# Optimization experiments

Hardware: AMD Instinct MI355X
Metric: run time of the kernel (lower is better)

## Reference

```python
import jax, jax.numpy as jnp
from jax import lax
import numpy as np

D_MODEL = 1024
BATCH = 2
SEQ = 8192
DEPTH = 1
DEC_BATCH = 8
DEC_SEQ = 32
PAST_LEN = 4096

CHUNK = 64
Q_BLOCK = 128
H_A = 8
NOPE = 64
ROPE = 32
DV = 64
Q_RANK = 384
KV_RANK = 256
ROPE_BASE = 10000.0
H_B = 8
D_HB = 64
D_FF = 2816
CONV_W = 3
EPS = 1e-6
NEG = -1e30
MLA_SCALE = (NOPE + ROPE) ** -0.5
SB_SCALE = D_HB ** -0.5
IN_SPLITS = [int(v) for v in np.cumsum([Q_RANK, KV_RANK, ROPE, H_B * D_HB, H_B * D_HB, H_B * D_HB, D_MODEL])]
N_IN = Q_RANK + KV_RANK + ROPE + 3 * H_B * D_HB + 2 * D_MODEL


def rms_norm(x, g):
    xf = x.astype(jnp.float32)
    y = xf * lax.rsqrt(jnp.mean(xf * xf, axis=-1, keepdims=True) + EPS)
    return (y * g.astype(jnp.float32)).astype(x.dtype)


def rope_tables(pos, dtype):
    inv = ROPE_BASE ** (-jnp.arange(0, ROPE, 2, dtype=jnp.float32) / ROPE)
    ang = pos.astype(jnp.float32)[:, None] * inv[None, :]
    return jnp.cos(ang).astype(dtype), jnp.sin(ang).astype(dtype)


def apply_rope(x, cos, sin):
    x1, x2 = x[..., :ROPE // 2], x[..., ROPE // 2:]
    return jnp.concatenate([x1 * cos - x2 * sin, x2 * cos + x1 * sin], axis=-1)


def mixer_inputs(h, pos, w_in, g_q_lat, w_uq, g_kv_lat):
    B, T, _ = h.shape
    p = h @ w_in
    q_lat, c_kv, k_r, q_b, k_b, v_b, g_a, g_b = jnp.split(p, IN_SPLITS, axis=-1)
    q = (rms_norm(q_lat, g_q_lat) @ w_uq).reshape(B, T, H_A, NOPE + ROPE)
    cos, sin = rope_tables(pos, h.dtype)
    q_nope = q[..., :NOPE]
    q_rope = apply_rope(q[..., NOPE:], cos[:, None, :], sin[:, None, :])
    k_rope = apply_rope(k_r, cos, sin)
    c_kv = rms_norm(c_kv, g_kv_lat)
    shp = (B, T, H_B, D_HB)
    return (q_nope, q_rope, c_kv, k_rope, q_b.reshape(shp), k_b.reshape(shp), v_b.reshape(shp),
            jax.nn.sigmoid(g_a), jax.nn.sigmoid(g_b))


def expand_latent(c_kv, w_uk, w_uv):
    B, S, _ = c_kv.shape
    return (c_kv @ w_uk).reshape(B, S, H_A, NOPE), (c_kv @ w_uv).reshape(B, S, H_A, DV)


def mla_attend(q_nope, q_rope, qpos, k_nope, k_rope, v, kpos):
    s = (jnp.einsum('bqhd,bshd->bhqs', q_nope, k_nope)
         + jnp.einsum('bqhr,bsr->bhqs', q_rope, k_rope)).astype(jnp.float32) * MLA_SCALE
    mask = (kpos[None, :] // CHUNK) <= (qpos[:, None] // CHUNK)
    p = jax.nn.softmax(jnp.where(mask, s, NEG), axis=-1)
    return jnp.einsum('bhqs,bshd->bqhd', p.astype(v.dtype), v)


def sb_attend(q, qpos, k, v, kpos):
    z = jnp.einsum('bqhd,bshd->bhqs', q, k).astype(jnp.float32) * SB_SCALE
    mask = kpos[None, :] < qpos[:, None]
    sp = jnp.where(mask, jax.nn.softplus(z), 0.0)
    later = lax.cumsum(sp, axis=3, reverse=True) - sp
    a = jnp.where(mask, jnp.exp(jax.nn.log_sigmoid(z) - later), 0.0)
    return jnp.einsum('bhqs,bshd->bqhd', a.astype(v.dtype), v)


def sweep_query_blocks(attend, qs, qpos, kvs, kpos):
    B, T = qs[0].shape[:2]
    nb = T // Q_BLOCK
    qs_b = tuple(jnp.moveaxis(q.reshape((B, nb, Q_BLOCK) + q.shape[2:]), 1, 0) for q in qs)
    qpos_b = qpos.reshape(nb, Q_BLOCK)

    def body(args):
        return attend(*args[:-1], args[-1], *kvs, kpos)

    out = lax.map(body, qs_b + (qpos_b,))
    return jnp.moveaxis(out, 0, 1).reshape((B, T) + out.shape[3:])


def conv_ffn(h, conv_state, w_up, conv_w, conv_b, w_down):
    T = h.shape[1]
    u = h @ w_up
    u_ext = jnp.concatenate([conv_state, u], axis=1)
    y = conv_b
    for i in range(CONV_W):
        y = y + conv_w[i] * u_ext[:, i:i + T]
    a, b = jnp.split(y, 2, axis=-1)
    return (jax.nn.gelu(a, approximate=True) * b) @ w_down, u_ext[:, T:]


def encoder_layer(x, c, pos, past, w_ada, b_ada, g_pre_mix, g_post_mix, g_pre_ffn, g_post_ffn,
                  w_in, g_q_lat, w_uq, g_kv_lat, w_uk, w_uv, w_proj_a, w_proj_b, w_out,
                  w_up, conv_w, conv_b, w_down):
    B, T, _ = x.shape
    ada = jax.nn.silu(c) @ w_ada + b_ada
    sh1, sc1, gt1, sh2, sc2, gt2 = [a[:, None, :] for a in jnp.split(ada, 6, axis=-1)]
    h = rms_norm(x, g_pre_mix) * (1 + sc1) + sh1
    q_nope, q_rope, c_kv, k_rope, q_b, k_b, v_b, g_a, g_b = mixer_inputs(h, pos, w_in, g_q_lat, w_uq, g_kv_lat)
    if past is None:
        k_nope, v_a = expand_latent(c_kv, w_uk, w_uv)
        o_a = sweep_query_blocks(mla_attend, (q_nope, q_rope), pos, (k_nope, k_rope, v_a), pos)
        o_b = sweep_query_blocks(sb_attend, (q_b,), pos, (k_b, v_b), pos)
        conv_state = jnp.zeros((B, CONV_W - 1, 2 * D_FF), x.dtype)
    else:
        past_ckv, past_krope, past_k, past_v, conv_state = past
        kpos = jnp.arange(past_ckv.shape[1] + T, dtype=jnp.int32)
        k_nope, v_a = expand_latent(jnp.concatenate([past_ckv, c_kv], axis=1), w_uk, w_uv)
        o_a = mla_attend(q_nope, q_rope, pos, k_nope, jnp.concatenate([past_krope, k_rope], axis=1), v_a, kpos)
        o_b = sb_attend(q_b, pos, jnp.concatenate([past_k, k_b], axis=1),
                        jnp.concatenate([past_v, v_b], axis=1), kpos)
    merged = (g_a * (o_a.reshape(B, T, H_A * DV) @ w_proj_a)
              + g_b * (o_b.reshape(B, T, H_B * D_HB) @ w_proj_b))
    x = x + gt1 * rms_norm(merged @ w_out, g_post_mix)
    h2 = rms_norm(x, g_pre_ffn) * (1 + sc2) + sh2
    f, new_conv = conv_ffn(h2, conv_state, w_up, conv_w, conv_b, w_down)
    x = x + gt2 * rms_norm(f, g_post_ffn)
    return x, (c_kv, k_rope, k_b, v_b, new_conv)


def setup_inputs(seed: int = 0) -> dict:
    key = jax.random.key(seed)
    ks = iter(jax.random.split(key, 40))
    nrm = lambda shape, s=1.0: jax.random.normal(next(ks), shape, jnp.float32) * s
    gain = lambda n: 1.0 + nrm((DEPTH, n), 0.05)
    L = DEPTH
    return {
        "x_prompt": nrm((BATCH, SEQ, D_MODEL)),
        "x_sample": nrm((DEC_BATCH, DEC_SEQ, D_MODEL)),
        "cache_mla_ckv": nrm((L, DEC_BATCH, PAST_LEN, KV_RANK)),
        "cache_mla_krope": nrm((L, DEC_BATCH, PAST_LEN, ROPE)),
        "cache_sb_k": nrm((L, DEC_BATCH, PAST_LEN, H_B, D_HB)),
        "cache_sb_v": nrm((L, DEC_BATCH, PAST_LEN, H_B, D_HB)),
        "state_ffn_conv": nrm((L, DEC_BATCH, CONV_W - 1, 2 * D_FF)),
        "c_prompt": nrm((BATCH, D_MODEL)),
        "c_sample": nrm((DEC_BATCH, D_MODEL)),
        "w_ada": nrm((L, D_MODEL, 6 * D_MODEL), D_MODEL ** -0.5),
        "b_ada": nrm((L, 6 * D_MODEL), 0.01),
        "g_pre_mix": gain(D_MODEL),
        "g_post_mix": gain(D_MODEL),
        "g_pre_ffn": gain(D_MODEL),
        "g_post_ffn": gain(D_MODEL),
        "w_in": nrm((L, D_MODEL, N_IN), D_MODEL ** -0.5),
        "g_q_lat": gain(Q_RANK),
        "w_uq": nrm((L, Q_RANK, H_A * (NOPE + ROPE)), Q_RANK ** -0.5),
        "g_kv_lat": gain(KV_RANK),
        "w_uk": nrm((L, KV_RANK, H_A * NOPE), KV_RANK ** -0.5),
        "w_uv": nrm((L, KV_RANK, H_A * DV), KV_RANK ** -0.5),
        "w_proj_a": nrm((L, H_A * DV, D_MODEL), (H_A * DV) ** -0.5),
        "w_proj_b": nrm((L, H_B * D_HB, D_MODEL), (H_B * D_HB) ** -0.5),
        "w_out": nrm((L, D_MODEL, D_MODEL), D_MODEL ** -0.5),
        "w_up": nrm((L, D_MODEL, 2 * D_FF), D_MODEL ** -0.5),
        "conv_w": nrm((L, CONV_W, 2 * D_FF), CONV_W ** -0.5),
        "conv_b": nrm((L, 2 * D_FF), 0.01),
        "w_down": nrm((L, D_FF, D_MODEL), D_FF ** -0.5),
    }


def reference(x_prompt, x_sample, cache_mla_ckv, cache_mla_krope, cache_sb_k, cache_sb_v, state_ffn_conv,
              c_prompt, c_sample, w_ada, b_ada, g_pre_mix, g_post_mix, g_pre_ffn, g_post_ffn,
              w_in, g_q_lat, w_uq, g_kv_lat, w_uk, w_uv, w_proj_a, w_proj_b, w_out,
              w_up, conv_w, conv_b, w_down):
    past_len = cache_mla_ckv.shape[2]
    pos_p = jnp.arange(x_prompt.shape[1], dtype=jnp.int32)
    pos_s = past_len + jnp.arange(x_sample.shape[1], dtype=jnp.int32)
    xp, xs = x_prompt, x_sample
    st_p = [[] for _ in range(5)]
    st_s = [[] for _ in range(5)]
    for l in range(DEPTH):
        w = (w_ada[l], b_ada[l], g_pre_mix[l], g_post_mix[l], g_pre_ffn[l], g_post_ffn[l],
             w_in[l], g_q_lat[l], w_uq[l], g_kv_lat[l], w_uk[l], w_uv[l], w_proj_a[l], w_proj_b[l], w_out[l],
             w_up[l], conv_w[l], conv_b[l], w_down[l])
        xp, sp = encoder_layer(xp, c_prompt, pos_p, None, *w)
        past = (cache_mla_ckv[l], cache_mla_krope[l], cache_sb_k[l], cache_sb_v[l], state_ffn_conv[l])
        xs, ss = encoder_layer(xs, c_sample, pos_s, past, *w)
        for i in range(5):
            st_p[i].append(sp[i])
            st_s[i].append(ss[i])
    p_ckv, p_kr, p_k, p_v, p_conv = [jnp.stack(a, axis=0) for a in st_p]
    s_ckv, s_kr, s_k, s_v, s_conv = [jnp.stack(a, axis=0) for a in st_s]
    return (xp, xs, p_ckv, p_kr, p_k, p_v, p_conv, s_ckv, s_kr, s_k, s_v, s_conv)
```

## Files before the change

### kernel.hip

```cpp
#include <hip/hip_runtime.h>
#include <hip/hip_cooperative_groups.h>
#include <stdint.h>
#include <stdio.h>
#include <string.h>
namespace cg = cooperative_groups;

typedef unsigned short bf16_t;
typedef short bf16x8 __attribute__((ext_vector_type(8)));
typedef short s16x4 __attribute__((ext_vector_type(4)));
typedef float f32x2 __attribute__((ext_vector_type(2)));
typedef float f32x4 __attribute__((ext_vector_type(4)));
typedef float f32x16 __attribute__((ext_vector_type(16)));
typedef unsigned u32x2 __attribute__((ext_vector_type(2)));
typedef unsigned u32x4 __attribute__((ext_vector_type(4)));
typedef __bf16 bf2_t __attribute__((ext_vector_type(2)));
#define DI __device__ __forceinline__

constexpr int DM = 1024, TP = 8192, MP = 16384, MS = 256, MT = 16640, PAST = 4096, SKEYS = 4128, SKP = 4160;
constexpr int KVROWS = MP + 8 * SKEYS;
constexpr int KVROWS_PAD = KVROWS + 64;
constexpr int DFF = 2816, DFF2 = 5632;
constexpr float EPS = 1e-6f;
constexpr float LOG2E = 1.4426950408889634f, LN2 = 0.6931471805599453f;
constexpr int NTHREADS = 512;
// ... 243 lines not shown
                    const int qi = fr & 3, row4 = row - qi;
                    bf16_t* vt; int ldv;
                    if (row4 < MP) { vt = P->vaT_p + (long)(row4 >> 13) * 512 * TP + (row4 & (TP - 1)); ldv = TP; }
                    else { const int r = row4 - MP, b = r / SKEYS; vt = P->vaT_s + (long)b * 512 * SKP + (r - b * SKEYS); ldv = SKP; }
#pragma unroll
                    EPI_COLS { const int c = cbase - 512 + bj * 128 + n * 16; const f32x4 vtr = quad_transpose(acc[ai][bj][m][n], qi);
                        if (row4 < KVROWS) store_bf4(vt + (long)(c + qi) * ldv, vtr); }
                } }
        } break;
        case E_PROJA: case E_PROJB: {
            const int goff = d.epi == E_PROJA ? 0 : 1024;
#pragma unroll
            EPI_ROWS { const int row = rbase + ai * 128 + m * 16;
#pragma unroll
                EPI_COLS { const int c = cbase + bj * 128 + n * 16; const u32x2 gw = *(const u32x2*)(P->gates + (long)row * 2048 + goff + c);
                    f32x4 gv = {bf_lo(gw.x), bf_hi(gw.x), bf_lo(gw.y), bf_hi(gw.y)}; f32x4 v = acc[ai][bj][m][n] * gv;
                    bf16_t* dst = P->merged + (long)row * 1024 + c;
                    if (d.epi == E_PROJB) { const u32x2 pw = *(const u32x2*)dst; f32x4 pv = {bf_lo(pw.x), bf_hi(pw.x), bf_lo(pw.y), bf_hi(pw.y)}; v += pv; }
                    store_bf4(dst, v); } }
        } break;
        case E_PLAIN: {
#pragma unroll
            EPI_ROWS { const int row = rbase + ai * 128 + m * 16;
#pragma unroll
                EPI_COLS store_bf4(d.C + (long)row * d.ldc + (cbase + bj * 128 + n * 16), acc[ai][bj][m][n]); }
        } break;
        case E_UP: {
            const int jc0 = pn * 128 + wc * 32 + fq * 4;
            if (pm != 64) {
                const int tq_ = otid(), arr = tq_ >> 6, c2 = (tq_ & 63) * 2, hfb = arr >> 2, kk = arr & 3;
                const float* src = (kk < 3 ? P->conv_w + kk * DFF2 : P->conv_b) + hfb * DFF + pn * 128 + c2;
                *(f32x2*)(xp + arr * 128 + c2) = *(const f32x2*)src;
                WAIT_L(0); BAR; asm volatile("" ::: "memory");
            }
            if (pm == 64) {
#pragma unroll
                EPI_ROWS { const int row = rbase + ai * 128 + m * 16, r = row - MP, t = r & 31;
                    float* cf = t >= 30 ? P->out + O_CONV_S + (long)((r >> 5) * 2 + (t - 30)) * DFF2 : nullptr;
#pragma unroll
                    EPI_COLS { const int c = (bj ? DFF : 0) + jc0 + n * 16; store_bf4(P->u + (long)r * DFF2 + c, acc[ai][bj][m][n]); if (cf) *(f32x4*)(cf + c) = acc[ai][bj][m][n]; } }
            } else {
#pragma unroll
                for (int ai = 0; ai < 2; ++ai)
#pragma unroll
                    for (int n = 0; n < 2; ++n) {
                        const int ca = jc0 + n * 16;
                        f32x4 pa1 = {0.f, 0.f, 0.f, 0.f}, pa2 = pa1, pb1 = pa1, pb2 = pa1;
#pragma unroll
                        for (int m = 0; m < 4; ++m) {
                            const int row = rbase + ai * 128 + m * 16;
                            const f32x4 va = acc[ai][0][m][n], vb = acc[ai][1][m][n];
                            const f32x4 ra1 = ror1_4(va), ra2 = ror2_4(va), rb1 = ror1_4(vb), rb2 = ror2_4(vb);
                            const f32x4 p1a = fr >= 1 ? ra1 : pa1, p2a = fr >= 2 ? ra2 : pa2, p1b = fr >= 1 ? rb1 : pb1, p2b = fr >= 2 ? rb2 : pb2;
                            const float* wl = xp + (ca - pn * 128);
                            f32x4 ya = *(const f32x4*)(wl + 3 * 128) + *(const f32x4*)(wl) * p2a; ya += *(const f32x4*)(wl + 128) * p1a; ya += *(const f32x4*)(wl + 2 * 128) * va;
                            f32x4 yb = *(const f32x4*)(wl + 7 * 128) + *(const f32x4*)(wl + 4 * 128) * p2b; yb += *(const f32x4*)(wl + 5 * 128) * p1b; yb += *(const f32x4*)(wl + 6 * 128) * vb;
                            const f32x4 g4 = {gelu_tanh(ya[0]) * yb[0], gelu_tanh(ya[1]) * yb[1], gelu_tanh(ya[2]) * yb[2], gelu_tanh(ya[3]) * yb[3]};
                            if (!(m == 0 && fr < 2)) store_bf4(P->g + (long)row * DFF + ca, g4);
                            const int blk = row >> 6;
                            if (m == 0 && fr < 2) { bf16_t* up = P->ub + (long)(blk * 4 + 2 + fr) * DFF2 + ca; store_bf4(up, va); store_bf4(up + DFF, vb); }
                            if (m == 3 && fr >= 14) { bf16_t* up = P->ub + (long)(blk * 4 + (fr - 14)) * DFF2 + ca; store_bf4(up, va); store_bf4(up + DFF, vb);
                                const int t = row & (TP - 1);
                                if (t >= TP - 2) { float* cf = P->out + O_CONV_P + (long)((row >> 13) * 2 + (t - (TP - 2))) * DFF2 + ca; *(f32x4*)cf = va; *(f32x4*)(cf + DFF) = vb; } }
                            pa1 = ra1; pa2 = ra2; pb1 = rb1; pb2 = rb2;
                            asm volatile("" ::: "memory");
                        }
                    }
            }
        } break;
        }
        }
        if (!has_next) break;
        ZERO_ACC;
        u = un; cA = nA; cB = nB; ++kun;
        if (wr == 1) BAR;
    }
    WAIT_V(0);
    BAR;
}

#define MFMA32(a, b, c) __builtin_amdgcn_mfma_f32_32x32x16_bf16((a), (b), (c), 0, 0, 0)
template <int KIND, int KSTEPS  >
DI void gemm_small(KP P, const bf16_t* A, int lda, const bf16_t* Bt, int ldb, int N, bf16_t* C, int ldc, char* lds) {
    const int tid = otid(), lane = tid & 63, w = tid >> 6, r = lane & 31, hh = lane >> 5, G = ogrid();
    const int ntask = 8 * (N >> 5);
    float* part = (float*)lds;
    for (int task = obid(); task < ntask; task += G) {
        const int cb = (task & 7) + 8 * (task >> 6), rb = (task >> 3) & 7, row0 = MP + rb * 32, col0 = cb * 32;
#pragma unroll
        for (int pass = 0; pass < (KIND == 2 ? 2 : 1); ++pass) {
            const bf16_t* ap = A + pass * 512 + (long)(row0 + r) * lda + w * (KSTEPS * 16) + 8 * hh;
            const bf16_t* bp = (pass ? P->WpbT : Bt) + (long)(col0 + r) * ldb + w * (KSTEPS * 16) + 8 * hh;
            f32x16 acc;
#pragma unroll
            for (int i = 0; i < 16; ++i) acc[i] = 0.f;
            constexpr int UN = KSTEPS > 11 ? 11 : KSTEPS;
#pragma unroll 1
            for (int s0 = 0; s0 < KSTEPS; s0 += UN) {
                bf16x8 af[UN], bf[UN];
#pragma unroll
                for (int s = 0; s < UN; ++s) { af[s] = *(const bf16x8*)(ap + (s0 + s) * 16); bf[s] = *(const bf16x8*)(bp + (s0 + s) * 16); }
#pragma unroll
                for (int s = 0; s < UN; ++s) acc = MFMA32(bf[s], af[s], acc);
            }
            float* pp = part + ((pass * 8 + w) * 32 + r) * 32 + 4 * hh;
#pragma unroll
            for (int g = 0; g < 4; ++g) *(f32x4*)(pp + 8 * g) = (f32x4){acc[4 * g], acc[4 * g + 1], acc[4 * g + 2], acc[4 * g + 3]};
        }
        __syncthreads();
        {
            const int e = tid * 2, rr = e >> 5, cc = e & 31;
            f32x2 s1 = {0.f, 0.f}, s2 = {0.f, 0.f};
#pragma unroll
            for (int ww = 0; ww < 8; ++ww) { s1 += *(const f32x2*)(part + (ww * 32 + rr) * 32 + cc); if (KIND == 2) s2 += *(const f32x2*)(part + ((8 + ww) * 32 + rr) * 32 + cc); }
            const long row = row0 + rr; const int col = col0 + cc;
            if (KIND == 1) { s1[0] = sigmoidf_(s1[0]); s1[1] = sigmoidf_(s1[1]); }
            if (KIND == 2) { const unsigned ga = *(const unsigned*)(P->gates + row * 2048 + col), gb = *(const unsigned*)(P->gates + row * 2048 + 1024 + col);
                s1[0] = s1[0] * bf_lo(ga) + s2[0] * bf_lo(gb); s1[1] = s1[1] * bf_hi(ga) + s2[1] * bf_hi(gb); }
            *(unsigned*)(C + row * ldc + col) = pk2(s1[0], s1[1]);
        }
        __syncthreads();
    }
}

DI int crow(int i, int h) { return (i & 3) + 8 * (i >> 2) + 4 * h; }

template <int MODE>
DI void attn_unit(KP P, char* lds, bool sample, int b, int h, int ublk) {
    constexpr int DQK = MODE == 0 ? 96 : 64, KS = DQK * 2 + 16, VS = 144, NS = DQK / 16;
    constexpr int KBYTES = 64 * KS, BUF = KBYTES + 64 * VS;
    const int tid = otid(), w = tid >> 6, lane = tid & 63, ql = lane & 31, hh = lane >> 5;
    const int kvrow0 = sample ? MP + b * SKEYS : b * TP;
    const int qrow0 = sample ? MP + b * 32 : b * TP + ublk * 256;
    const int ntiles = sample ? 65 : 4 * (ublk + 1);
    const int t0 = sample ? 0 : ublk * 256 + w * 32, tq = t0 + ql;
    int klim, wmax, wmin;
    if (MODE == 0) { if (sample) { klim = wmax = wmin = SKEYS; } else { klim = ((tq >> 6) + 1) << 6; wmax = (((t0 + 31) >> 6) + 1) << 6; wmin = ((t0 >> 6) + 1) << 6; } }
    else { if (sample) { klim = PAST + tq; wmax = PAST + 31; wmin = PAST; } else { klim = tq; wmax = t0 + 31; wmin = t0; } }
    const bool wactive = sample ? (w == 0) : true;
    const bf16_t* Kp; const bf16_t* Qp; const bf16_t* VT; int ldq; long ldv;
    if (MODE == 0) { Kp = P->kva + (long)kvrow0 * 512 + h * 64; Qp = P->q + (long)qrow0 * 768 + h * 96; ldq = 768;
        VT = sample ? P->vaT_s + (long)(b * 512 + h * 64) * SKP : P->vaT_p + (long)(b * 512 + h * 64) * TP; }
    else { Kp = P->kb + (long)kvrow0 * 512 + h * 64; Qp = P->qb + (long)qrow0 * 512 + h * 64; ldq = 512;
        VT = sample ? P->vbT_s + (long)(b * 512 + h * 64) * SKP : P->vbT_p + (long)(b * 512 + h * 64) * TP; }
    ldv = sample ? SKP : TP;
    const bf16_t* Kr = P->krope + (long)kvrow0 * 32;

    bf16x8 qf[NS];
    if (wactive) {
        const bf16_t* qp = Qp + (long)(w * 32 + ql) * ldq + 8 * hh;
#pragma unroll
        for (int s = 0; s < NS; ++s) qf[s] = *(const bf16x8*)(qp + 16 * s);
    } else {
#pragma unroll
        for (int s = 0; s < NS; ++s) qf[s] = (bf16x8){0, 0, 0, 0, 0, 0, 0, 0};
    }
    f32x16 O0, O1;
#pragma unroll
    for (int i = 0; i < 16; ++i) { O0[i] = 0.f; O1[i] = 0.f; }
    float mrun = -INFINITY, lrun = 0.f, carry = 0.f;
    bool wdone = !wactive;
    volatile int* flags = (volatile int*)(lds + 65536 + 64);

    u32x4 rk0, rk1, rv;
    const int krow_s = tid >> 3, kc_s = tid & 7, rrow_s = tid >> 2, rc_s = tid & 3;
    const bool f32path = (MODE == 1) && sample;
    const float* Kf = P->c_sbk + ((long)b * PAST * 512 + h * 64); const float* Vf = P->c_sbv + ((long)b * PAST * 512 + h * 64);
    auto load_tile = [&](int kt) {
        if (f32path && kt < 64) {
            const float* kp_ = Kf + (long)(kt * 64 + krow_s) * 512 + kc_s * 8; const float* vp_ = Vf + (long)(kt * 64 + krow_s) * 512 + kc_s * 8;
            const f32x4 a0 = *(const f32x4*)kp_, a1 = *(const f32x4*)(kp_ + 4), c0 = *(const f32x4*)vp_, c1 = *(const f32x4*)(vp_ + 4);
            rk0.x = pk2(a0[0], a0[1]); rk0.y = pk2(a0[2], a0[3]); rk0.z = pk2(a1[0], a1[1]); rk0.w = pk2(a1[2], a1[3]);
            rv.x = pk2(c0[0], c0[1]); rv.y = pk2(c0[2], c0[3]); rv.z = pk2(c1[0], c1[1]); rv.w = pk2(c1[2], c1[3]);
            return;
        }
        rk0 = *(const u32x4*)(Kp + (long)(kt * 64 + krow_s) * 512 + kc_s * 8);
        if (MODE == 0 && tid < 256) rk1 = *(const u32x4*)(Kr + (long)(kt * 64 + rrow_s) * 32 + rc_s * 8);
        rv = *(const u32x4*)(VT + (long)krow_s * ldv + kt * 64 + kc_s * 8);
    };
    auto store_tile = [&](int buf, int kt) {
        char* kb_ = lds + buf * BUF; char* vb_ = kb_ + KBYTES;
        *(u32x4*)(kb_ + krow_s * KS + kc_s * 16) = rk0;
        if (f32path && kt < 64) {
#pragma unroll
            for (int e = 0; e < 4; ++e) { *(bf16_t*)(vb_ + (kc_s * 8 + 2 * e) * VS + krow_s * 2) = (bf16_t)(rv[e] & 0xffff); *(bf16_t*)(vb_ + (kc_s * 8 + 2 * e + 1) * VS + krow_s * 2) = (bf16_t)(rv[e] >> 16); }
            return;
        }
        if (MODE == 0 && tid < 256) *(u32x4*)(kb_ + rrow_s * KS + 128 + rc_s * 16) = rk1;
        *(u32x4*)(vb_ + krow_s * VS + kc_s * 16) = rv;
    };
    load_tile(ntiles - 1); store_tile(0, ntiles - 1);
    __syncthreads();
    for (int it = 0; it < ntiles; ++it) {
        const int kt = ntiles - 1 - it, cur = it & 1;
        if (it + 1 < ntiles) load_tile(kt - 1);
        if (wactive && !wdone && kt * 64 < wmax) {
            const char* kb_ = lds + cur * BUF; const char* vb_ = kb_ + KBYTES;
            f32x16 S0, S1;
#pragma unroll
            for (int i = 0; i < 16; ++i) { S0[i] = 0.f; S1[i] = 0.f; }
#pragma unroll
            for (int s = 0; s < NS; ++s) {
                const bf16x8 k0 = *(const bf16x8*)(kb_ + ql * KS + (16 * s + 8 * hh) * 2);
                const bf16x8 k1 = *(const bf16x8*)(kb_ + (32 + ql) * KS + (16 * s + 8 * hh) * 2);
                S0 = MFMA32(k0, qf[s], S0); S1 = MFMA32(k1, qf[s], S1);
            }
            const bool need_mask = (kt * 64 + 64 > wmin);
            const int kbase = kt * 64 + 4 * hh;
            if (MODE == 0) {
                if (need_mask) {
#pragma unroll
                    for (int i = 0; i < 16; ++i) { const int key = kbase + (i & 3) + 8 * (i >> 2);
                        if (key >= klim) S0[i] = -INFINITY; if (key + 32 >= klim) S1[i] = -INFINITY; }
                }
                float mx = S0[0];
#pragma unroll
                for (int i = 1; i < 16; ++i) mx = fmaxf(mx, S0[i]);
#pragma unroll
                for (int i = 0; i < 16; ++i) mx = fmaxf(mx, S1[i]);
                mx = fmaxf(mx, __shfl_xor(mx, 32));
                const float mnew = fmaxf(mrun, mx);
                const float alpha = __builtin_amdgcn_exp2f(mrun - mnew);
                mrun = mnew;
                float ps = 0.f;
#pragma unroll
                for (int i = 0; i < 16; ++i) { S0[i] = __builtin_amdgcn_exp2f(S0[i] - mnew); S1[i] = __builtin_amdgcn_exp2f(S1[i] - mnew); ps += S0[i] + S1[i]; }
                lrun = lrun * alpha + ps;
#pragma unroll
                for (int i = 0; i < 16; ++i) { O0[i] *= alpha; O1[i] *= alpha; }
            } else {
                float gs[2][4], gp[2][4];
                f32x16 SP0, SP1;
#pragma unroll
                for (int i = 0; i < 16; ++i) { const int key = kbase + (i & 3) + 8 * (i >> 2);
                    { const float z = S0[i]; const float t = __builtin_amdgcn_exp2f(-fabsf(z) * LOG2E); float sp = fmaxf(z, 0.f) + LN2 * __builtin_amdgcn_logf(1.0f + t);
                      if (need_mask && key >= klim) sp = 0.f; SP0[i] = sp; }
                    { const float z = S1[i]; const float t = __builtin_amdgcn_exp2f(-fabsf(z) * LOG2E); float sp = fmaxf(z, 0.f) + LN2 * __builtin_amdgcn_logf(1.0f + t);
                      if (need_mask && key + 32 >= klim) sp = 0.f; SP1[i] = sp; } }
#pragma unroll
                for (int g = 0; g < 4; ++g) { gs[0][g] = (SP0[4 * g] + SP0[4 * g + 1]) + (SP0[4 * g + 2] + SP0[4 * g + 3]);
                    gs[1][g] = (SP1[4 * g] + SP1[4 * g + 1]) + (SP1[4 * g + 2] + SP1[4 * g + 3]); }
#pragma unroll
                for (int g = 0; g < 4; ++g) { gp[0][g] = __shfl_xor(gs[0][g], 32); gp[1][g] = __shfl_xor(gs[1][g], 32); }
                float running = carry;
#pragma unroll
                for (int blk = 1; blk >= 0; --blk)
#pragma unroll
                    for (int g = 3; g >= 0; --g) {
                        const float sum1 = hh ? gs[blk][g] : gp[blk][g], sum0 = hh ? gp[blk][g] : gs[blk][g];
                        const float mybase = hh ? running : running + sum1;
                        running += sum0 + sum1;
                        float later = mybase;
#pragma unroll
                        for (int j = 3; j >= 0; --j) { const int i = 4 * g + j; const int key = kbase + j + 8 * g + 32 * blk;
                            const float z = blk ? S1[i] : S0[i], sp = blk ? SP1[i] : SP0[i];
                            float a = __builtin_amdgcn_exp2f((z - sp - later) * LOG2E);
                            if (need_mask && key >= klim) a = 0.f;
                            later += sp;
                            if (blk) S1[i] = a; else S0[i] = a; }
                    }
                carry = running;
                wdone = __all((carry > 104.0f) || (klim <= 0));
            }
            bf16x8 pf[2][2];
#pragma unroll
            for (int s = 0; s < 2; ++s) {
                u32x4 a, c;
                a.x = pk2(S0[8 * s], S0[8 * s + 1]); a.y = pk2(S0[8 * s + 2], S0[8 * s + 3]); a.z = pk2(S0[8 * s + 4], S0[8 * s + 5]); a.w = pk2(S0[8 * s + 6], S0[8 * s + 7]);
                c.x = pk2(S1[8 * s], S1[8 * s + 1]); c.y = pk2(S1[8 * s + 2], S1[8 * s + 3]); c.z = pk2(S1[8 * s + 4], S1[8 * s + 5]); c.w = pk2(S1[8 * s + 6], S1[8 * s + 7]);
                pf[0][s] = __builtin_bit_cast(bf16x8, a); pf[1][s] = __builtin_bit_cast(bf16x8, c);
            }
#pragma unroll
            for (int blk = 0; blk < 2; ++blk)
#pragma unroll
                for (int s = 0; s < 2; ++s) {
                    const int koff = (32 * blk + 16 * s + 4 * hh) * 2;
                    const s16x4 lo0 = *(const s16x4*)(vb_ + ql * VS + koff), hi0 = *(const s16x4*)(vb_ + ql * VS + koff + 16);
                    const s16x4 lo1 = *(const s16x4*)(vb_ + (32 + ql) * VS + koff), hi1 = *(const s16x4*)(vb_ + (32 + ql) * VS + koff + 16);
                    const bf16x8 v0 = __builtin_shufflevector(lo0, hi0, 0, 1, 2, 3, 4, 5, 6, 7), v1 = __builtin_shufflevector(lo1, hi1, 0, 1, 2, 3, 4, 5, 6, 7);
                    O0 = MFMA32(v0, pf[blk][s], O0); O1 = MFMA32(v1, pf[blk][s], O1);
                }
        }
        if (it + 1 < ntiles) store_tile(cur ^ 1, kt - 1);
        if (MODE == 1 && lane == 0) flags[(it & 1) * 8 + w] = wdone ? 1 : 0;
        __syncthreads();
        if (MODE == 1) { int alld = 1;
#pragma unroll
            for (int ww = 0; ww < 8; ++ww) alld &= flags[(it & 1) * 8 + ww];
            if (alld) break; }
    }
    if (wactive) {
        float inv = 1.0f;
        if (MODE == 0) { const float lt = lrun + __shfl_xor(lrun, 32); inv = 1.0f / lt; }
        bf16_t* op = P->o + (long)(qrow0 + w * 32 + ql) * 1024 + (MODE == 0 ? 0 : 512) + h * 64 + 4 * hh;
#pragma unroll
        for (int g = 0; g < 4; ++g) {
            f32x4 a = {O0[4 * g] * inv, O0[4 * g + 1] * inv, O0[4 * g + 2] * inv, O0[4 * g + 3] * inv};
            f32x4 c = {O1[4 * g] * inv, O1[4 * g + 1] * inv, O1[4 * g + 2] * inv, O1[4 * g + 3] * inv};
            store_bf4(op + 8 * g, a); store_bf4(op + 32 + 8 * g, c);
        }
    }
}

DI void attn_phase(KP P, char* lds, int cidx) {
    unsigned* slot = (unsigned*)(lds + 65536);
    for (;;) {
        if (threadIdx.x == 0) *slot = atomicAdd(P->ctr + cidx, 1u);
        __syncthreads();
        const unsigned idx = *slot;
        __syncthreads();
        if (idx >= 1152u) break;
        bool sample; int mode, b, h, ublk = 0;
        if (idx < 128u) { sample = true; mode = idx >> 6; b = (idx >> 3) & 7; h = idx & 7; }
        else { const int j = idx - 128; sample = false; ublk = 31 - (j >> 5); const int r = j & 31; mode = r >> 4; b = (r >> 3) & 1; h = r & 7; }
        if (mode == 0) attn_unit<0>(P, lds, sample, b, h, ublk); else attn_unit<1>(P, lds, sample, b, h, ublk);
    }
}

DI void phase0(KP P, char* lds) {
    const int tid = otid(), G = ogrid(), bid = obid(), w = tid >> 6, lane = tid & 63;
    for (int item = bid; item < 96; item += G) {
        float* sc = (float*)lds; float* red = (float*)(lds + 40960);
        for (int i = tid; i < 10240; i += NTHREADS) { const int bb = i >> 10, k = i & 1023; const float cv = bb < 2 ? P->c_p[bb * 1024 + k] : P->c_s[(bb - 2) * 1024 + k]; sc[i] = cv / (1.0f + __expf(-cv)); }
        __syncthreads();
        const int col = item * 64 + lane;
        float a0 = 0, a1 = 0, a2 = 0, a3 = 0, a4 = 0, a5 = 0, a6 = 0, a7 = 0, a8 = 0, a9 = 0;
        for (int k0 = w * 128; k0 < w * 128 + 128; k0 += 16) {
            float wv[16];
#pragma unroll
            for (int j = 0; j < 16; ++j) wv[j] = P->w_ada[(long)(k0 + j) * 6144 + col];
#pragma unroll
            for (int j = 0; j < 16; ++j) { const int k = k0 + j;
                a0 += sc[k] * wv[j]; a1 += sc[1024 + k] * wv[j]; a2 += sc[2048 + k] * wv[j]; a3 += sc[3072 + k] * wv[j]; a4 += sc[4096 + k] * wv[j];
                a5 += sc[5120 + k] * wv[j]; a6 += sc[6144 + k] * wv[j]; a7 += sc[7168 + k] * wv[j]; a8 += sc[8192 + k] * wv[j]; a9 += sc[9216 + k] * wv[j]; }
        }
        float* rr = red + w * 640 + lane;
        rr[0] = a0; rr[64] = a1; rr[128] = a2; rr[192] = a3; rr[256] = a4; rr[320] = a5; rr[384] = a6; rr[448] = a7; rr[512] = a8; rr[576] = a9;
        __syncthreads();
        for (int i = tid; i < 640; i += NTHREADS) { float s = 0.f; for (int ww = 0; ww < 8; ++ww) s += red[ww * 640 + i];
            const int bb = i >> 6, l = i & 63; P->ada[bb * 6144 + item * 64 + l] = s + P->b_ada[item * 64 + l]; }
        __syncthreads();
    }
    {
        float* tile = (float*)lds;
        for (int it = (bid + 96) % G; it < P->ntj_tiles; it += G) {
            int j = 0;
#pragma unroll
            for (int q = 1; q < 16; ++q) if (it >= P->tj[q].tile0) j = q;
            TJob J; J.src = P->tj[j].src; J.kscale = P->tj[j].kscale; J.dst = P->tj[j].dst; J.lds = P->tj[j].lds; J.coff = P->tj[j].coff; J.ldd = P->tj[j].ldd;
            J.Klen = P->tj[j].Klen; J.Nlen = P->tj[j].Nlen; J.zero = P->tj[j].zero; J.tile0 = P->tj[j].tile0;
            const int lt = it - J.tile0, nk = J.Klen >> 6, tk = lt % nk, tn = lt / nk, k0 = tk * 64, n0 = tn * 256;
            f32x4 lv[8];
#pragma unroll
            for (int r = 0; r < 8; ++r) { const int e = tid + r * NTHREADS, kk = e >> 6, n4 = (e & 63) * 4;
                lv[r] = (f32x4){0.f, 0.f, 0.f, 0.f};
                if (J.zero == 2) { const int nn_ = n0 + n4, sc_ = (nn_ >> 8) * 128 + (nn_ & 127) + ((nn_ >> 7) & 1) * DFF;
                    lv[r] = *(const f32x4*)(J.src + (long)(k0 + kk) * J.lds + sc_); }
                else if (!J.zero && n0 + n4 < J.Nlen) lv[r] = *(const f32x4*)(J.src + (long)(k0 + kk) * J.lds + J.coff + n0 + n4); }
#pragma unroll
            for (int r = 0; r < 8; ++r) { const int e = tid + r * NTHREADS, kk = e >> 6, n4 = (e & 63) * 4;
                f32x4 v = lv[r]; if (J.kscale) v *= J.kscale[k0 + kk];
                float* tp = tile + kk * 257 + n4; tp[0] = v[0]; tp[1] = v[1]; tp[2] = v[2]; tp[3] = v[3]; }
            __syncthreads();
#pragma unroll
            for (int r = 0; r < 4; ++r) { const int e = tid + r * NTHREADS, nn = e >> 3, kc = (e & 7) * 8;
                if (n0 + nn < J.Nlen) { const float* tp = tile + kc * 257 + nn; u32x4 o;
                    o.x = pk2(tp[0], tp[257]); o.y = pk2(tp[2 * 257], tp[3 * 257]); o.z = pk2(tp[4 * 257], tp[5 * 257]); o.w = pk2(tp[6 * 257], tp[7 * 257]);
                    *(u32x4*)(J.dst + (long)(n0 + nn) * J.ldd + k0 + kc) = o; } }
            __syncthreads();
        }
    }
    const long gt = (long)bid * NTHREADS + tid, gn = (long)G * NTHREADS;
    for (long i0 = gt; i0 < 8L * PAST * 64; i0 += 4 * gn) { f32x4 v[4];
#pragma unroll
        for (int r = 0; r < 4; ++r) { const long i = i0 + r * gn; if (i < 8L * PAST * 64) v[r] = *(const f32x4*)(P->c_ckv + i * 4); }
#pragma unroll
        for (int r = 0; r < 4; ++r) { const long i = i0 + r * gn; if (i < 8L * PAST * 64) { const long row = i >> 6; const int c = (int)(i & 63) * 4; const int bb = (int)(row >> 12), sq = (int)(row & 4095);
            store_bf4(P->latent + (long)(MP + bb * SKEYS + sq) * 256 + c, v[r]); } } }
    for (long i0 = gt; i0 < 8L * PAST * 8; i0 += 4 * gn) { f32x4 v[4];
#pragma unroll
        for (int r = 0; r < 4; ++r) { const long i = i0 + r * gn; if (i < 8L * PAST * 8) v[r] = *(const f32x4*)(P->c_kr + i * 4); }
#pragma unroll
        for (int r = 0; r < 4; ++r) { const long i = i0 + r * gn; if (i < 8L * PAST * 8) { const long row = i >> 3; const int c = (int)(i & 7) * 4; const int bb = (int)(row >> 12), sq = (int)(row & 4095);
            store_bf4(P->krope + (long)(MP + bb * SKEYS + sq) * 32 + c, v[r]); } } }
    for (long i = gt; i < 8L * 512 * 8; i += gn) { const long r = i >> 3; const int c = (int)(i & 7) * 4; const u32x2 z = {0u, 0u};
        *(u32x2*)(P->vaT_s + r * SKP + SKEYS + c) = z; *(u32x2*)(P->vbT_s + r * SKP + SKEYS + c) = z; }
    for (long i = gt; i < (long)TP * 16; i += gn) { const int pos = (int)(i >> 4), fi = (int)(i & 15);
        const float inv = exp2f(-(float)fi * (13.287712379549449f / 16.0f));
        const float ang = (float)pos * inv;
        const double rev = (double)ang * 0.15915494309189535; const float fr_ = (float)(rev - floor(rev));
        P->ropeT[i * 2] = __builtin_amdgcn_cosf(fr_); P->ropeT[i * 2 + 1] = __builtin_amdgcn_sinf(fr_); }
}

DI void phase_h(KP P) {
    const int tid_ = otid(), lane = tid_ & 63, gw = obid() * 8 + (tid_ >> 6), nw = ogrid() * 8;
    for (int row = gw; row < MT; row += nw) {
        const float* xr = row < MP ? P->x_p + (long)row * DM : P->x_s + (long)(row - MP) * DM;
        const float* ad = P->ada + ada_b(row) * 6144;
        f32x4 v[4]; float s = 0.f;
#pragma unroll
        for (int i = 0; i < 4; ++i) { v[i] = *(const f32x4*)(xr + i * 256 + lane * 4); s += v[i][0] * v[i][0] + v[i][1] * v[i][1] + v[i][2] * v[i][2] + v[i][3] * v[i][3]; }
#pragma unroll
        for (int o = 1; o < 64; o <<= 1) s += __shfl_xor(s, o);
        const float rstd = rsqrtf(s * (1.0f / DM) + EPS);
#pragma unroll
        for (int i = 0; i < 4; ++i) { const int c = i * 256 + lane * 4;
            const f32x4 g = *(const f32x4*)(P->g_pre_mix + c), sh = *(const f32x4*)(ad + c), scl = *(const f32x4*)(ad + 1024 + c);
            store_bf4(P->h + (long)row * DM + c, v[i] * rstd * g * (1.0f + scl) + sh); }
    }
}

DI void phase_mid(KP P) {
    const int tid_ = otid(), lane = tid_ & 63, gw = obid() * 8 + (tid_ >> 6), nw = ogrid() * 8;
    for (int row = gw; row < MT; row += nw) {
        const float* xr = row < MP ? P->x_p + (long)row * DM : P->x_s + (long)(row - MP) * DM;
        const float* ad = P->ada + ada_b(row) * 6144;
        f32x4 mv[4]; float s = 0.f;
#pragma unroll
        for (int i = 0; i < 4; ++i) { const u32x2 wv = *(const u32x2*)(P->m2 + (long)row * DM + i * 256 + lane * 4);
            mv[i] = (f32x4){bf_lo(wv.x), bf_hi(wv.x), bf_lo(wv.y), bf_hi(wv.y)}; s += mv[i][0] * mv[i][0] + mv[i][1] * mv[i][1] + mv[i][2] * mv[i][2] + mv[i][3] * mv[i][3]; }
#pragma unroll
        for (int o = 1; o < 64; o <<= 1) s += __shfl_xor(s, o);
        const float rstd = rsqrtf(s * (1.0f / DM) + EPS);
        float s2 = 0.f;
#pragma unroll
        for (int i = 0; i < 4; ++i) { const int c = i * 256 + lane * 4;
            const f32x4 xv = *(const f32x4*)(xr + c), g = *(const f32x4*)(P->g_post_mix + c), gt = *(const f32x4*)(ad + 2048 + c);
            mv[i] = xv + gt * (mv[i] * rstd * g);
            *(f32x4*)(P->out + O_Y + (long)row * DM + c) = mv[i];
            s2 += mv[i][0] * mv[i][0] + mv[i][1] * mv[i][1] + mv[i][2] * mv[i][2] + mv[i][3] * mv[i][3]; }
#pragma unroll
        for (int o = 1; o < 64; o <<= 1) s2 += __shfl_xor(s2, o);
        const float rstd2 = rsqrtf(s2 * (1.0f / DM) + EPS);
#pragma unroll
        for (int i = 0; i < 4; ++i) { const int c = i * 256 + lane * 4;
            const f32x4 g = *(const f32x4*)(P->g_pre_ffn + c), sh = *(const f32x4*)(ad + 3072 + c), scl = *(const f32x4*)(ad + 4096 + c);
            store_bf4(P->h2 + (long)row * DM + c, mv[i] * rstd2 * g * (1.0f + scl) + sh); }
    }
}

DI void phase_final(KP P) {
    const int tid_ = otid(), lane = tid_ & 63, gw = obid() * 8 + (tid_ >> 6), nw = ogrid() * 8;
    for (int row = gw; row < MT; row += nw) {
        const float* ad = P->ada + ada_b(row) * 6144;
        f32x4 fv[4]; float s = 0.f;
#pragma unroll
        for (int i = 0; i < 4; ++i) { const u32x2 wv = *(const u32x2*)(P->f + (long)row * DM + i * 256 + lane * 4);
            fv[i] = (f32x4){bf_lo(wv.x), bf_hi(wv.x), bf_lo(wv.y), bf_hi(wv.y)}; s += fv[i][0] * fv[i][0] + fv[i][1] * fv[i][1] + fv[i][2] * fv[i][2] + fv[i][3] * fv[i][3]; }
#pragma unroll
        for (int o = 1; o < 64; o <<= 1) s += __shfl_xor(s, o);
        const float rstd = rsqrtf(s * (1.0f / DM) + EPS);
#pragma unroll
        for (int i = 0; i < 4; ++i) { const int c = i * 256 + lane * 4; float* yp = P->out + O_Y + (long)row * DM + c;
            const f32x4 xv = *(const f32x4*)yp, g = *(const f32x4*)(P->g_post_ffn + c), gt = *(const f32x4*)(ad + 5120 + c);
            *(f32x4*)yp = xv + gt * (fv[i] * rstd * g); }
    }
}


DI void load8(const bf16_t* p, float (&o)[8]) { const u32x4 w = *(const u32x4*)p;
#pragma unroll
    for (int e = 0; e < 4; ++e) { o[2 * e] = bf_lo(w[e]); o[2 * e + 1] = bf_hi(w[e]); } }
DI void phase_convfix(KP P) {
    const long gt = (long)obid() * NTHREADS + otid(), gn = (long)ogrid() * NTHREADS;
    for (long i = gt; i < 768L * 352; i += gn) {
        const int ri = (int)(i / 352), c = (int)(i % 352) * 8;
        float u0[2][8], u1[2][8], u2[2][8];
        long grow;
        if (ri < 512) {
            const int B = ri >> 1, rsel = ri & 1; const bool first = ((B * 64) & (TP - 1)) == 0; grow = (long)B * 64 + rsel;
            const bf16_t* cur = P->ub + (long)(B * 4) * DFF2 + c; const bf16_t* prv = P->ub + (long)((B > 0 ? B - 1 : 0) * 4) * DFF2 + c;
#pragma unroll
            for (int hf = 0; hf < 2; ++hf) {
                load8(cur + (long)(2 + rsel) * DFF2 + hf * DFF, u2[hf]);
                if (rsel == 0) { if (first) { for (int e = 0; e < 8; ++e) { u1[hf][e] = 0.f; u0[hf][e] = 0.f; } } else { load8(prv + (long)1 * DFF2 + hf * DFF, u1[hf]); load8(prv + hf * DFF, u0[hf]); } }
                else { load8(cur + (long)2 * DFF2 + hf * DFF, u1[hf]); if (first) { for (int e = 0; e < 8; ++e) u0[hf][e] = 0.f; } else load8(prv + (long)1 * DFF2 + hf * DFF, u0[hf]); }
            }
        } else {
            const int r = ri - 512, t = r & 31, bs = r >> 5; grow = (long)MP + r;
            const float* st = P->c_conv + (long)bs * 2 * DFF2 + c;
#pragma unroll
            for (int hf = 0; hf < 2; ++hf) {
                load8(P->u + (long)r * DFF2 + hf * DFF + c, u2[hf]);
                if (t >= 1) load8(P->u + (long)(r - 1) * DFF2 + hf * DFF + c, u1[hf]); else { for (int e = 0; e < 8; ++e) u1[hf][e] = st[DFF2 + hf * DFF + e]; }
                if (t >= 2) load8(P->u + (long)(r - 2) * DFF2 + hf * DFF + c, u0[hf]); else { for (int e = 0; e < 8; ++e) u0[hf][e] = st[(long)t * DFF2 + hf * DFF + e]; }
            }
        }
        float y[2][8];
#pragma unroll
        for (int hf = 0; hf < 2; ++hf)
#pragma unroll
            for (int e = 0; e < 8; ++e) { const int cc = hf * DFF + c + e;
                y[hf][e] = P->conv_b[cc] + P->conv_w[cc] * u0[hf][e] + P->conv_w[DFF2 + cc] * u1[hf][e] + P->conv_w[2 * DFF2 + cc] * u2[hf][e]; }
        u32x4 ov;
#pragma unroll
        for (int e = 0; e < 4; ++e) ov[e] = pk2(gelu_tanh(y[0][2 * e]) * y[1][2 * e], gelu_tanh(y[0][2 * e + 1]) * y[1][2 * e + 1]);
        *(u32x4*)(P->g + grow * DFF + c) = ov;
    }
}

#define XB_TMO      128
#define XB_XCNT(j)  (256  + 64 * (j))
#define XB_XSUB(j)  (1280 + 64 * (j))
#define XB_XGEN(j)  (2304 + 64 * (j))
#define XB_TOP      3328
#define XB_TOPGEN   3392
#define XCD_BAR_WORDS 3456
#define XB_SPIN_CAP (1u << 18)
DI unsigned xb_ld(unsigned* p)              { return __hip_atomic_load(p, __ATOMIC_RELAXED, __HIP_MEMORY_SCOPE_AGENT); }
DI unsigned xb_add(unsigned* p, unsigned v) { return __hip_atomic_fetch_add(p, v, __ATOMIC_RELAXED, __HIP_MEMORY_SCOPE_AGENT); }
DI unsigned xb_xcc_id() { return (unsigned)__builtin_amdgcn_s_getreg((3 << 11) | 20) & 0xFu; }
#define XB_SPIN(cond, bar) do { unsigned _sp = 0; while (cond) { __builtin_amdgcn_s_sleep(1); \
    if ((++_sp & 255u) == 0u) { if (xb_ld(&(bar)[XB_TMO])) break; if (_sp > XB_SPIN_CAP) { atomicAdd(&(bar)[XB_TMO], 1u); break; } } } } while (0)
DI void xcd_barrier_complete(unsigned* bar, unsigned x, unsigned& nloc, unsigned& nx) {
    const unsigned G = gridDim.x;
    unsigned sum, cnt, mine, sp = 0u;
    for (;;) {
        sum = 0u; cnt = 0u; mine = 0u;
#pragma unroll
        for (unsigned j = 0; j < 16; ++j) { const unsigned c = xb_ld(&bar[XB_XCNT(j)]); sum += c; cnt += (c > 0u) ? 1u : 0u; mine = (j == x) ? c : mine; }
        if (sum == G) break;
        __builtin_amdgcn_s_sleep(1);
        if ((++sp & 255u) == 0u) { if (xb_ld(&bar[XB_TMO])) break; if (sp > XB_SPIN_CAP) { atomicAdd(&bar[XB_TMO], 1u); break; } }
    }
    nloc = mine > 0u ? mine : 1u; nx = cnt > 0u ? cnt : 1u;
}
DI void grid_barrier(char* lds) {
    asm volatile("s_waitcnt vmcnt(0)" ::: "memory");
    __syncthreads();
    if (threadIdx.x == 0) {
        unsigned* bar = kparams()->bar; const unsigned x = xb_xcc_id();
        volatile LAS unsigned* st = (volatile LAS unsigned*)(lds + 131072 + 2048);
        __builtin_amdgcn_s_waitcnt(0);
        unsigned nloc = st[0], nx = st[1];
        if (nloc == 0u) { xcd_barrier_complete(bar, x, nloc, nx); st[0] = nloc; st[1] = nx; }
        const unsigned old = xb_add(&bar[XB_XSUB(x)], 1u);
        const unsigned gen = old / nloc;
        if (old + 1u == (gen + 1u) * nloc) {
            __builtin_amdgcn_fence(__ATOMIC_RELEASE, "agent");
            asm volatile("s_waitcnt vmcnt(0)" ::: "memory");
            const unsigned og = xb_add(&bar[XB_TOP], 1u);
            const unsigned tg = og / nx;
            if (og + 1u == (tg + 1u) * nx) xb_add(&bar[XB_TOPGEN], 1u);
            else XB_SPIN(xb_ld(&bar[XB_TOPGEN]) == tg, bar);
            __builtin_amdgcn_fence(__ATOMIC_ACQUIRE, "agent");
            xb_add(&bar[XB_XGEN(x)], 1u);
            asm volatile("s_waitcnt vmcnt(0)" ::: "memory");
        } else {
            XB_SPIN(xb_ld(&bar[XB_XGEN(x)]) == gen, bar);
            __builtin_amdgcn_fence(__ATOMIC_ACQUIRE, "agent");
            asm volatile("s_waitcnt vmcnt(0)" ::: "memory");
        }
    }
    __syncthreads();
}

__global__ void __launch_bounds__(NTHREADS) fwd_megakernel(Params Pval) {
    extern __shared__ __attribute__((aligned(16))) char lds[];
    cg::grid_group grid = cg::this_grid();
    const int lo = kparams()->phase_lo, hi = kparams()->phase_hi;
#define PH(n) if (lo <= (n) && (n) < hi)
#define SYNC(n) if (lo <= (n) && (n) + 1 < hi) grid_barrier(lds)
    if (hi > 1000) grid.sync();
    { volatile LAS unsigned* st = (volatile LAS unsigned*)(lds + 131072 + 2048);
      if (threadIdx.x == 0) { st[0] = 0u; st[1] = 0u; }
      __syncthreads();
      if (threadIdx.x == 0) (void)xb_add(&kparams()->bar[XB_XCNT(xb_xcc_id())], 1u); }
    PH(0) phase0(kparams(), lds);
#ifdef PROBE_P0
    __syncthreads(); phase0(kparams(), lds);
#endif
#ifdef PROBE_SYNC
    for (int i = 0; i < 24; ++i) grid_barrier(lds);
#endif
    SYNC(0);
    PH(1) phase_h(kparams());
#ifdef PROBE_ROWS
    phase_h(kparams());
#endif
    SYNC(1);
    for (int ph = 2; ph <= 12; ++ph) {
        if (ph == 4) { PH(4) attn_phase(kparams(), lds, 0);
#ifdef PROBE_ATTN2
            __syncthreads(); attn_phase(kparams(), lds, 1);
#endif
            SYNC(4); continue; }
        if (ph == 8) { PH(8) phase_mid(kparams());
#ifdef PROBE_ROWS
            phase_mid(kparams());
#endif
            SYNC(8); continue; }
        if (ph == 10) { PH(10) phase_convfix(kparams());

            SYNC(10); continue; }
        if (ph == 12) { PH(12) phase_final(kparams()); continue; }
        if (lo <= ph && ph < hi) {
            const int npass = (ph == 3 || ph == 6) ? 2 : 1;
            for (int pass = 0; pass < npass; ++pass) {
                GemmDesc d; d.C = nullptr; d.ldc = 0; d.start = 0; KP P = kparams();
                switch (ph) {
                case 2: d.A = P->h; d.lda = DM; d.Bt = P->WinT; d.ldb = DM; d.K = DM; d.nM = 65; d.nN = 9; d.epi = E_INPROJ; break;
                case 3: if (pass == 0) { d.A = P->qlat; d.lda = 384; d.Bt = P->WuqT; d.ldb = 384; d.K = 384; d.nM = 65; d.nN = 3; d.epi = E_UQ; }
                        else { d.A = P->latent; d.lda = 256; d.Bt = P->WukvT; d.ldb = 256; d.K = 256; d.nM = 193; d.nN = 4; d.epi = E_UKV; d.start = 195; } break;
                case 5: d.A = P->h; d.lda = DM; d.Bt = P->WgT; d.ldb = DM; d.K = DM; d.nM = 64; d.nN = 8; d.epi = E_GATE; break;
                case 6: d.A = P->o + pass * 512; d.lda = DM; d.Bt = pass ? P->WpbT : P->WpaT; d.ldb = 512; d.K = 512; d.nM = 64; d.nN = 4; d.epi = pass ? E_PROJB : E_PROJA; break;
                case 7: d.A = P->merged; d.lda = DM; d.Bt = P->WoutT; d.ldb = DM; d.K = DM; d.nM = 64; d.nN = 4; d.epi = E_PLAIN; d.C = P->m2; d.ldc = DM; break;
                case 9: d.A = P->h2; d.lda = DM; d.Bt = P->WupT; d.ldb = DM; d.K = DM; d.nM = 65; d.nN = 22; d.epi = E_UP; break;
                default: d.A = P->g; d.lda = DFF; d.Bt = P->WdownT; d.ldb = DFF; d.K = DFF; d.nM = 64; d.nN = 4; d.epi = E_PLAIN; d.C = P->f; d.ldc = DM; break;
                }
                gemm_run(d, lds);
#ifdef PROBE_GEMM2
                if (ph == PROBE_GEMM2 && !(ph == 6 && pass == 0)) { __syncthreads(); if (ph == 6) { GemmDesc d0 = d; d0.A = P->o; d0.Bt = P->WpaT; d0.epi = E_PROJA; gemm_run(d0, lds); } gemm_run(d, lds); }
#endif
            }
        }
        if (lo <= ph && ph < hi) {
            KP P = kparams();
            if (ph == 5) gemm_small<1, 8>(P, P->h, DM, P->WgT, DM, 2048, P->gates, 2048, lds);
// ... 108 lines not shown
```

Baseline: 1.257 ms.

## Add dedicated MLA attention path with 128-key double-buffered LDS tiles

Replaces the generic attention unit for the MLA softmax branch with a specialized routine that processes 128-key tiles per iteration, prefetching the next tile into registers while computing on the current one in double-buffered LDS. This halves the number of tile iterations and barriers per unit and amortizes online-softmax rescaling across more keys. It uses more LDS (two larger buffers), moving the scheduler slot offset, which may reduce occupancy and waste work on partially masked tiles.

```diff
diff --git a/kernel.hip b/kernel.hip
--- a/kernel.hip
+++ b/kernel.hip
@@ -569,8 +569,116 @@
     }
 }
 
+DI void attn_mla128(KP P, char* lds, bool sample, int b, int h, int ublk) {
+    constexpr int KS = 208, VS = 272, KBYTES = 128 * KS, BUF = KBYTES + 64 * VS;
+    const int tid = otid(), w = tid >> 6, lane = tid & 63, ql = lane & 31, hh = lane >> 5;
+    const int kvrow0 = sample ? MP + b * SKEYS : b * TP;
+    const int qrow0 = sample ? MP + b * 32 : b * TP + ublk * 256;
+    const int ntiles = sample ? 33 : 2 * (ublk + 1);
+    const int t0 = sample ? 0 : ublk * 256 + w * 32;
+    const int wmax = sample ? SKEYS : ((((t0 + 31) >> 6) + 1) << 6);
+    const bool wactive = sample ? (w == 0) : true;
+    const bf16_t* Kp = P->kva + (long)kvrow0 * 512 + h * 64; const bf16_t* Qp = P->q + (long)qrow0 * 768 + h * 96;
+    const bf16_t* VT = sample ? P->vaT_s + (long)(b * 512 + h * 64) * SKP : P->vaT_p + (long)(b * 512 + h * 64) * TP;
+    const long ldv = sample ? SKP : TP;
+    const bf16_t* Kr = P->krope + (long)kvrow0 * 32;
+    bf16x8 qf[6];
+    if (wactive) { const bf16_t* qp = Qp + (long)(w * 32 + ql) * 768 + 8 * hh;
+#pragma unroll
+        for (int s = 0; s < 6; ++s) qf[s] = *(const bf16x8*)(qp + 16 * s); }
+    else {
+#pragma unroll
+        for (int s = 0; s < 6; ++s) qf[s] = (bf16x8){0, 0, 0, 0, 0, 0, 0, 0}; }
+    f32x16 O0, O1;
+#pragma unroll
+    for (int i = 0; i < 16; ++i) { O0[i] = 0.f; O1[i] = 0.f; }
+    float mrun = -INFINITY, lrun = 0.f;
+    u32x4 rk[2], rr, rv[2];
+    auto load_tile = [&](int kt) {
+#pragma unroll
+        for (int i = 0; i < 2; ++i) { const int c = tid + i * 512;
+            rk[i] = *(const u32x4*)(Kp + (long)(kt * 128 + (c >> 3)) * 512 + (c & 7) * 8);
+            rv[i] = *(const u32x4*)(VT + (long)(c >> 4) * ldv + kt * 128 + (c & 15) * 8); }
+        rr = *(const u32x4*)(Kr + (long)(kt * 128 + (tid >> 2)) * 32 + (tid & 3) * 8);
+    };
+    auto store_tile = [&](int buf) {
+        char* kb_ = lds + buf * BUF; char* vb_ = kb_ + KBYTES;
+#pragma unroll
+        for (int i = 0; i < 2; ++i) { const int c = tid + i * 512;
+            *(u32x4*)(kb_ + (c >> 3) * KS + (c & 7) * 16) = rk[i];
+            *(u32x4*)(vb_ + (c >> 4) * VS + (c & 15) * 16) = rv[i]; }
+        *(u32x4*)(kb_ + (tid >> 2) * KS + 128 + (tid & 3) * 16) = rr;
+    };
+    load_tile(ntiles - 1); store_tile(0);
+    __syncthreads();
+    for (int it = 0; it < ntiles; ++it) {
+        const int kt = ntiles - 1 - it, cur = it & 1;
+        if (it + 1 < ntiles) load_tile(kt - 1);
+        if (wactive && kt * 128 < wmax) {
+            const char* kb_ = lds + cur * BUF; const char* vb_ = kb_ + KBYTES;
+            const int nblk = (wmax - kt * 128) >> 5;
+            f32x16 S[4];
+#pragma unroll
+            for (int blk = 0; blk < 4; ++blk) {
+#pragma unroll
+                for (int i = 0; i < 16; ++i) S[blk][i] = 0.f;
+#pragma unroll
+                for (int s = 0; s < 6; ++s) { const bf16x8 kf = *(const bf16x8*)(kb_ + (32 * blk + ql) * KS + (16 * s + 8 * hh) * 2); S[blk] = MFMA32(kf, qf[s], S[blk]); }
+            }
+            if (nblk < 4) {
+#pragma unroll
+                for (int blk = 1; blk < 4; ++blk) if (blk >= nblk) {
+#pragma unroll
+                    for (int i = 0; i < 16; ++i) S[blk][i] = -INFINITY; }
+            }
+            float mx = S[0][0];
+#pragma unroll
+            for (int blk = 0; blk < 4; ++blk)
+#pragma unroll
+                for (int i = 0; i < 16; ++i) mx = fmaxf(mx, S[blk][i]);
+            mx = fmaxf(mx, __shfl_xor(mx, 32));
+            const float mnew = fmaxf(mrun, mx);
+            const float alpha = __builtin_amdgcn_exp2f(mrun - mnew);
+            mrun = mnew;
+            float ps = 0.f;
+#pragma unroll
+            for (int blk = 0; blk < 4; ++blk)
+#pragma unroll
+                for (int i = 0; i < 16; ++i) { S[blk][i] = __builtin_amdgcn_exp2f(S[blk][i] - mnew); ps += S[blk][i]; }
+            lrun = lrun * alpha + ps;
+#pragma unroll
+            for (int i = 0; i < 16; ++i) { O0[i] *= alpha; O1[i] *= alpha; }
+#pragma unroll
+            for (int blk = 0; blk < 4; ++blk)
+#pragma unroll
+                for (int s = 0; s < 2; ++s) {
+                    u32x4 a;
+                    a.x = pk2(S[blk][8 * s], S[blk][8 * s + 1]); a.y = pk2(S[blk][8 * s + 2], S[blk][8 * s + 3]); a.z = pk2(S[blk][8 * s + 4], S[blk][8 * s + 5]); a.w = pk2(S[blk][8 * s + 6], S[blk][8 * s + 7]);
+                    const bf16x8 pf = __builtin_bit_cast(bf16x8, a);
+                    const int koff = (32 * blk + 16 * s + 4 * hh) * 2;
+                    const s16x4 lo0 = *(const s16x4*)(vb_ + ql * VS + koff), hi0 = *(const s16x4*)(vb_ + ql * VS + koff + 16);
+                    const s16x4 lo1 = *(const s16x4*)(vb_ + (32 + ql) * VS + koff), hi1 = *(const s16x4*)(vb_ + (32 + ql) * VS + koff + 16);
+                    const bf16x8 v0 = __builtin_shufflevector(lo0, hi0, 0, 1, 2, 3, 4, 5, 6, 7), v1 = __builtin_shufflevector(lo1, hi1, 0, 1, 2, 3, 4, 5, 6, 7);
+                    O0 = MFMA32(v0, pf, O0); O1 = MFMA32(v1, pf, O1);
+                }
+        }
+        if (it + 1 < ntiles) store_tile(cur ^ 1);
+        __syncthreads();
+    }
+    if (wactive) {
+        const float lt = lrun + __shfl_xor(lrun, 32); const float inv = 1.0f / lt;
+        bf16_t* op = P->o + (long)(qrow0 + w * 32 + ql) * 1024 + h * 64 + 4 * hh;
+#pragma unroll
+        for (int g = 0; g < 4; ++g) {
+            f32x4 a = {O0[4 * g] * inv, O0[4 * g + 1] * inv, O0[4 * g + 2] * inv, O0[4 * g + 3] * inv};
+            f32x4 c = {O1[4 * g] * inv, O1[4 * g + 1] * inv, O1[4 * g + 2] * inv, O1[4 * g + 3] * inv};
+            store_bf4(op + 8 * g, a); store_bf4(op + 32 + 8 * g, c);
+        }
+    }
+}
+
 DI void attn_phase(KP P, char* lds, int cidx) {
-    unsigned* slot = (unsigned*)(lds + 65536);
+    unsigned* slot = (unsigned*)(lds + 131072 + 3072);
     for (;;) {
         if (threadIdx.x == 0) *slot = atomicAdd(P->ctr + cidx, 1u);
         __syncthreads();
@@ -580,7 +688,7 @@
         bool sample; int mode, b, h, ublk = 0;
         if (idx < 128u) { sample = true; mode = idx >> 6; b = (idx >> 3) & 7; h = idx & 7; }
         else { const int j = idx - 128; sample = false; ublk = 31 - (j >> 5); const int r = j & 31; mode = r >> 4; b = (r >> 3) & 1; h = r & 7; }
-        if (mode == 0) attn_unit<0>(P, lds, sample, b, h, ublk); else attn_unit<1>(P, lds, sample, b, h, ublk);
+        if (mode == 0) attn_mla128(P, lds, sample, b, h, ublk); else attn_unit<1>(P, lds, sample, b, h, ublk);
     }
 }
 
```

After: 1.234 ms. About the same (-1.8%).
